# Kernel tuning notes

Measured on AMD Instinct MI355X. Metric: run time of the kernel, lower is better.

The kernel has to match this reference:

```python
import jax
import jax.numpy as jnp
from jax import lax

D_MODEL = 2048
BATCH = 1
SEQ = 8192
DEPTH = 2

GRID_W = 64
CTX_LEN = 256
EPS = 1e-6
D_FF = 5632
N_MOD = 9
N_BRANCH = 4
BR_W = 512

HG_HEADS = 4
HG_DK = 128
HG_DV = 128
HG_CHUNK = 64

RW_HEADS = 8
RW_HD = 64
RW_W = RW_HEADS * RW_HD
RW_DECAY_LORA = 64
RW_AAA_LORA = 64
RW_GN_EPS = 64e-5

NA_HEADS = 8
NA_HD = 64
NA_WIN_R = 8
NA_WIN_C = 16

WA_HEADS = 8
WA_KV_HEADS = 2
WA_HD = 64
WA_WINDOW = 128
WA_BLOCK = 128
ROPE_BASE = 10000.0

HG_SPLIT = (HG_HEADS * HG_DK,) * 3 + (HG_HEADS * HG_DV,) * 2
RW_SPLIT = (RW_W,) * 4 + (RW_DECAY_LORA,) * 2 + (RW_AAA_LORA,) * 2
NA_SPLIT = (NA_HEADS * NA_HD,) * 3
WA_SPLIT = (WA_HEADS * WA_HD, WA_KV_HEADS * WA_HD, WA_KV_HEADS * WA_HD)
RW_COLS = sum(RW_SPLIT)
MIX_SPLIT = (sum(HG_SPLIT), RW_COLS, sum(NA_SPLIT), sum(WA_SPLIT), N_BRANCH * D_MODEL)
P_TOTAL = sum(MIX_SPLIT)


def split_cols(t, widths):
    out, start = [], 0
    for w in widths:
        out.append(t[..., start:start + w])
        start += w
    return out


def rmsnorm(x, g):
    x32 = x.astype(jnp.float32)
    y = x32 * lax.rsqrt(jnp.mean(x32 * x32, axis=-1, keepdims=True) + EPS)
    return (y * g.astype(jnp.float32)).astype(x.dtype)


def modulate(x, g, shift, scale):
    return rmsnorm(x, g) * (1.0 + scale[:, None]) + shift[:, None]


def swiglu_half(x, g, shift, scale, gate, wi, wo):
    a, b = split_cols(modulate(x, g, shift, scale) @ wi, (D_FF, D_FF))
    return x + 0.5 * gate[:, None] * ((jax.nn.silu(a) * b) @ wo)


def rope_half(t, pos):
    n = t.shape[-1] // 2
    inv = ROPE_BASE ** (-jnp.arange(n, dtype=jnp.float32) / n)
    ang = pos.astype(jnp.float32)[:, None] * inv[None, :]
    cos, sin = jnp.cos(ang)[None, :, None, :], jnp.sin(ang)[None, :, None, :]
    t32 = t.astype(jnp.float32)
    t1, t2 = t32[..., :n], t32[..., n:]
    return jnp.concatenate([t1 * cos - t2 * sin, t1 * sin + t2 * cos], -1).astype(t.dtype)


def axial_rope(t, rows, cols):
    h = t.shape[-1] // 2
    return jnp.concatenate([rope_half(t[..., :h], rows), rope_half(t[..., h:], cols)], -1)


def context_attention(qc, kc, vc, sink):
    L = kc.shape[1]
    s = jnp.einsum('blkgd,bmkd->bkglm', qc, kc).astype(jnp.float32)
    if sink is not None:
        s_sink = jnp.broadcast_to(sink.astype(jnp.float32)[None, :, :, None, None], s.shape[:-1] + (1,))
        s = jnp.concatenate([s, s_sink], -1)
    p = jax.nn.softmax(s, axis=-1)[..., :L].astype(vc.dtype)
    return jnp.einsum('bkglm,bmkd->blkgd', p, vc)


def gla_chunk_scan(S0, q, logf, k, v, reverse):
    if reverse:
        q, logf, k, v = [jnp.flip(t, axis=1) for t in (q, logf, k, v)]
    B, T, H, K = q.shape
    V = v.shape[-1]
    n = T // HG_CHUNK

    def to_chunks(t):
        return t.reshape(B, n, HG_CHUNK, H, t.shape[-1]).transpose(1, 0, 3, 2, 4)

    lower = jnp.tril(jnp.ones((HG_CHUNK, HG_CHUNK), dtype=bool))[:, :, None]

    def step(S, inp):
        qc, gc, kc, vc = inp
        b = jnp.cumsum(gc, axis=2)
        diff = b[:, :, :, None, :] - b[:, :, None, :, :]
        dec = jnp.exp(jnp.where(lower, diff, -jnp.inf))
        att = jnp.einsum('bhtk,bhsk,bhtsk->bhts', qc, kc, dec)
        o = jnp.einsum('bhts,bhsv->bhtv', att, vc) + jnp.einsum('bhtk,bhkv->bhtv', qc * jnp.exp(b), S)
        b_end = b[:, :, -1]
        S = jnp.exp(b_end)[..., None] * S + jnp.einsum('bhsk,bhsv->bhkv', kc * jnp.exp(b_end[:, :, None] - b), vc)
        return S, o

    S, o = lax.scan(step, S0, tuple(to_chunks(t) for t in (q, logf, k, v)))
    o = o.transpose(1, 0, 3, 2, 4).reshape(B, T, H, V)
    if reverse:
        o = jnp.flip(o, axis=1)
    return S, o


def hgrn2_branch(u, uc, lb_logits, layer, norm_w, need_ctx):
    lbs = []
    for d in range(2):
        cum = jnp.cumsum(jax.nn.softmax(lb_logits[d].astype(jnp.float32), axis=0), axis=0)
        lbs.append(cum[layer] - cum[0])

    def prep(t):
        B, T = t.shape[:2]
        q, f_fw, f_bw, i, g = split_cols(t.astype(jnp.float32), HG_SPLIT)
        heads = lambda a: a.reshape(B, T, HG_HEADS, -1)
        gates = []
        for fr, lb in ((f_fw, lbs[0]), (f_bw, lbs[1])):
            f = lb + (1.0 - lb) * jax.nn.sigmoid(fr)
            gates.append((heads(jnp.log(f)), heads(1.0 - f)))
        return heads(q), heads(i), g, gates

    def finish(o, g, dtype):
        B, T = g.shape[:2]
        o = rmsnorm(o, norm_w.reshape(HG_HEADS, HG_DV)).reshape(B, T, -1)
        return (o * jax.nn.silu(g)).astype(dtype)

    q_l, i_l, g_l, gates_l = prep(u)
    q_c, i_c, g_c, gates_c = prep(uc)
    S0 = jnp.zeros((u.shape[0], HG_HEADS, HG_DK, HG_DV), jnp.float32)
    outs_l, outs_c = [], []
    for d, reverse in enumerate((False, True)):
        S_c, o_c = gla_chunk_scan(S0, q_c, gates_c[d][0], gates_c[d][1], i_c, reverse)
        _, o_l = gla_chunk_scan(S_c, q_l, gates_l[d][0], gates_l[d][1], i_l, reverse)
        outs_l.append(o_l)
        outs_c.append(o_c)
    y = finish(outs_l[0] + outs_l[1], g_l, u.dtype)
    yc = finish(outs_c[0] + outs_c[1], g_c, uc.dtype) if need_ctx else None
    return y, yc


def token_shift(u, taps):
    up = jnp.pad(u, ((0, 0), (1, 1), (0, 0)))
    return taps[0] * up[:, :-2] + taps[1] * up[:, 1:-1] + taps[2] * up[:, 2:]


def rwkv7_prep(t, taps, w0, w2, a0, a2, k_k, k_a):
    B, T = t.shape[:2]
    t = token_shift(t, taps).astype(jnp.float32)
    r, k, v, g, wd_f, wd_b, ad_f, ad_b = split_cols(t, RW_SPLIT)
    heads = lambda a: a.reshape(B, T, RW_HEADS, RW_HD)
    kk = heads(k * k_k)
    kk = kk * lax.rsqrt(jnp.sum(kk * kk, axis=-1, keepdims=True) + EPS)
    dirs = []
    for d, (wd, ad) in enumerate(((wd_f, ad_f), (wd_b, ad_b))):
        log_w = -jax.nn.softplus(-(w0[d] + jnp.tanh(wd) @ w2[d])) - 0.5
        a = jax.nn.sigmoid(a0[d] + ad @ a2[d])
        k_d = k * (1.0 + (a - 1.0) * k_a)
        dirs.append((heads(jnp.exp(-jnp.exp(log_w))), heads(a) * kk, heads(k_d)))
    return heads(r), kk, heads(v), jax.nn.sigmoid(g), dirs


def rwkv7_scan(S0, r, decay, kk, akk, v, kd, reverse):
    def step(S, inp):
        r_t, w_t, kk_t, akk_t, v_t, k_t = inp
        sk = jnp.einsum('bhvk,bhk->bhv', S, kk_t)
        S = S * w_t[:, :, None, :] - sk[..., None] * akk_t[:, :, None, :] + v_t[..., None] * k_t[:, :, None, :]
        return S, jnp.einsum('bhvk,bhk->bhv', S, r_t)

    xs = tuple(jnp.swapaxes(t, 0, 1) for t in (r, decay, kk, akk, v, kd))
    S, o = lax.scan(step, S0, xs, reverse=reverse)
    return S, jnp.swapaxes(o, 0, 1)


def rwkv7_finish(o, prep, r_k, ln_w, ln_b, dtype):
    r, kk, v, g, dirs = prep
    B, T = g.shape[:2]
    mu = jnp.mean(o, axis=-1, keepdims=True)
    var = jnp.mean(jnp.square(o - mu), axis=-1, keepdims=True)
    o = (o - mu) * lax.rsqrt(var + RW_GN_EPS) * ln_w.reshape(RW_HEADS, RW_HD) + ln_b.reshape(RW_HEADS, RW_HD)
    kd_sum = dirs[0][2] + dirs[1][2]
    bonus = jnp.sum(r * kd_sum * r_k, axis=-1, keepdims=True) * v
    return ((o + bonus).reshape(B, T, -1) * g).astype(dtype)


def rwkv7_branch(u, uc, taps, w0, w2, a0, a2, k_k, k_a, r_k, ln_w, ln_b, need_ctx):
    p_l = rwkv7_prep(u, taps, w0, w2, a0, a2, k_k, k_a)
    p_c = rwkv7_prep(uc, taps, w0, w2, a0, a2, k_k, k_a)
    S0 = jnp.zeros((u.shape[0], RW_HEADS, RW_HD, RW_HD), jnp.float32)
    outs_l, outs_c = [], []
    for d, reverse in enumerate((False, True)):
        dec_c, akk_c, kd_c = p_c[4][d]
        dec_l, akk_l, kd_l = p_l[4][d]
        S_c, o_c = rwkv7_scan(S0, p_c[0], dec_c, p_c[1], akk_c, p_c[2], kd_c, reverse)
        _, o_l = rwkv7_scan(S_c, p_l[0], dec_l, p_l[1], akk_l, p_l[2], kd_l, reverse)
        outs_l.append(o_l)
        outs_c.append(o_c)
    y = rwkv7_finish(outs_l[0] + outs_l[1], p_l, r_k, ln_w, ln_b, u.dtype)
    yc = rwkv7_finish(outs_c[0] + outs_c[1], p_c, r_k, ln_w, ln_b, uc.dtype) if need_ctx else None
    return y, yc


def neighborhood_attention(q, k, v, kc, vc, rpb):
    B, T, H, d = q.shape
    rows = T // GRID_W
    wr = min(NA_WIN_R, rows)
    wc = NA_WIN_C
    qg = q.reshape(B, rows, GRID_W, H, d)
    kg = k.reshape(B, rows, GRID_W, H, d)
    vg = v.reshape(B, rows, GRID_W, H, d)
    col = jnp.arange(GRID_W)
    col_idx = jnp.clip(col - wc // 2, 0, GRID_W - wc)[:, None] + jnp.arange(wc)[None, :]
    col_bias_idx = col_idx - col[:, None] + (NA_WIN_C - 1)

    def one_row(i):
        rs = jnp.clip(i - wr // 2, 0, rows - wr)
        row_bias_idx = rs + jnp.arange(wr) - i + (NA_WIN_R - 1)
        kr = lax.dynamic_slice_in_dim(kg, rs, wr, axis=1)[:, :, col_idx]
        vr = lax.dynamic_slice_in_dim(vg, rs, wr, axis=1)[:, :, col_idx]
        qi = lax.dynamic_index_in_dim(qg, i, axis=1, keepdims=False)
        bias = rpb[:, row_bias_idx[:, None, None], col_bias_idx[None]]
        s_loc = jnp.einsum('bjhd,bajchd->bhjac', qi, kr) + bias.transpose(0, 2, 1, 3)[None]
        s_ctx = jnp.einsum('bjhd,blhd->bhjl', qi, kc)
        s = jnp.concatenate([s_loc.reshape(B, H, GRID_W, wr * wc), s_ctx], -1).astype(jnp.float32)
        p = jax.nn.softmax(s, axis=-1).astype(v.dtype)
        p_loc = p[..., :wr * wc].reshape(B, H, GRID_W, wr, wc)
        return jnp.einsum('bhjac,bajchd->bjhd', p_loc, vr) + jnp.einsum('bhjl,blhd->bjhd', p[..., wr * wc:], vc)

    out = lax.map(one_row, jnp.arange(rows))
    return out.transpose(1, 0, 2, 3, 4).reshape(B, T, H, d)


def na_branch(u, uc, qn, kn, rpb, need_ctx):
    def qkv(t):
        B, T = t.shape[:2]
        q, k, v = [a.reshape(B, T, NA_HEADS, NA_HD) for a in split_cols(t, NA_SPLIT)]
        return rmsnorm(q, qn) * NA_HD ** -0.5, rmsnorm(k, kn), v

# ... rest of the reference not shown
```

## Files before the change

kernel.hip:

```cpp
#include <hip/hip_runtime.h>
#include <cstdio>
#include <cstdint>

#ifndef PROBE_MODE
#define PROBE_MODE 0
#endif
#ifndef MK_ONE_LAUNCH
#define MK_ONE_LAUNCH 1
#endif

#define LAS __attribute__((address_space(3)))
#define GAS __attribute__((address_space(1)))
typedef unsigned short bf16_t;
typedef short bf16x8 __attribute__((ext_vector_type(8)));
typedef float f32x4 __attribute__((ext_vector_type(4)));
typedef float f32x2 __attribute__((ext_vector_type(2)));
typedef unsigned u32x4 __attribute__((ext_vector_type(4)));
typedef unsigned u32x2 __attribute__((ext_vector_type(2)));

constexpr int D = 2048, SEQ = 8192, CTX = 256, MT = SEQ + CTX, DEPTH = 2, DFF = 5632, NMOD = 9, MODW = NMOD * D;
constexpr int GRID_W = 64;
constexpr int PTOT = 15360, P32W = 4864, PAW = 2304, GLW = 8192;
constexpr int HG_OFF = 0, RW_OFF = 2560, RWC = 2304;
constexpr int NCH = MT / 64;
// ... 419 lines not shown
            for (int m = 0; m < 4; ++m) { const int row = row0 + ai * HALF + m * 16;
#pragma unroll
                for (int bj = 0; bj < 2; ++bj) {
                    const u32x4 gw = *(const u32x4*)(GL + (size_t)row * GLW + 3 * D + col0 + bj * HALF);
                    const unsigned wg[4] = {gw.x, gw.y, gw.z, gw.w};
                    float o[8];
#pragma unroll
                    for (int j = 0; j < 4; ++j) {
                        o[2 * j] = acc[ai][bj][m][j >> 1][(j & 1) * 2] * __builtin_amdgcn_rcpf(1.0f + __expf(-bf2f(wg[j] & 0xffffu)));
                        o[2 * j + 1] = acc[ai][bj][m][j >> 1][(j & 1) * 2 + 1] * __builtin_amdgcn_rcpf(1.0f + __expf(-bf2f(wg[j] >> 16)));
                    }
                    u32x4 w; w.x = cvt_pk_bf16(o[0], o[1]); w.y = cvt_pk_bf16(o[2], o[3]); w.z = cvt_pk_bf16(o[4], o[5]); w.w = cvt_pk_bf16(o[6], o[7]);
                    *(u32x4*)(MG + (size_t)row * D + col0 + bj * HALF) = w; } }
    }
};
}

enum { I_X = 0, I_C, I_CTX, I_CCTX, I_ADAW, I_ADAB, I_NF1, I_NMIX, I_NF2, I_F1WI, I_F1WO, I_F2WI, I_F2WO, I_WIN, I_HGLB, I_HGNORM, I_RWSHIFT, I_RWW0, I_RWW2, I_RWA0, I_RWA2,
       I_RWKK, I_RWKA, I_RWRK, I_RWLNW, I_RWLNB, I_NAQN, I_NAKN, I_NARPB, I_WAQN, I_WAKN, I_WASINK, I_WBR, I_WOUT, N_IN };
struct Args { const float* in[N_IN]; float* out; unsigned char* ws; int ph_lo, ph_hi; };
struct Ctx {
    LAS unsigned char* lds;
    int tid, lane, wave, bid, G;
    const Args __attribute__((address_space(4)))* ka; float* out; unsigned char* ws;
};
#define WSP(T, off) ((T*)(C.ws + (off)))
__device__ __forceinline__ void relaunder(Ctx& C) {
    int t = C.tid, b = C.bid, g = C.G;
    asm volatile("" : "+v"(t), "+v"(b), "+v"(g));
    C.tid = t; C.lane = t & 63; C.wave = __builtin_amdgcn_readfirstlane(t >> 6); C.bid = __builtin_amdgcn_readfirstlane(b); C.G = __builtin_amdgcn_readfirstlane(g);
}

__device__ __forceinline__ void transpose_item(const float* W, int K, int N, bf16_t* WT, int mode, LAS float* scr, int item, int lane, int ldw = 0, int coff = 0) {
    if (ldw == 0) ldw = K;
    const int nblk = N / 32, kb = item / nblk, nb = item % nblk, k0 = 64 * kb, n0 = 32 * nb;
    int drow0 = n0;
    if (mode == 1) { const int half = n0 / DFF, j0 = n0 % DFF; drow0 = 256 * (j0 / 128) + 128 * half + (j0 % 128); }
    { const int kr = lane >> 3, n4 = lane & 7;
      f32x4 v[8];
#pragma unroll
      for (int i = 0; i < 8; ++i) v[i] = *(const f32x4*)(W + (size_t)(k0 + 8 * i + kr) * N + n0 + 4 * n4);
#pragma unroll
      for (int i = 0; i < 8; ++i)
#pragma unroll
          for (int j = 0; j < 4; ++j) scr[(8 * i + kr) * 33 + 4 * n4 + j] = v[i][j]; }
    LDS_WAIT(); asm volatile("" ::: "memory");
    const int c = lane & 7;
#pragma unroll
    for (int j = 0; j < 4; ++j) { const int n = (lane >> 3) + 8 * j; const LAS float* s = scr + (8 * c) * 33 + n;
        u32x4 o; o.x = pk2(s[0 * 33], s[1 * 33]); o.y = pk2(s[2 * 33], s[3 * 33]); o.z = pk2(s[4 * 33], s[5 * 33]); o.w = pk2(s[6 * 33], s[7 * 33]);
        *(u32x4*)(WT + (size_t)(drow0 + n) * ldw + coff + k0 + 8 * c) = o; }
    LDS_WAIT(); asm volatile("" ::: "memory");
}
__device__ __forceinline__ void phase_convert(Ctx& C, int l, int mask, int b0, int nbk) {
    LAS float* scr = (LAS float*)(C.lds + C.wave * 16384);
    const int gw = b0 * NWAVES + C.wave, NGW = nbk * NWAVES;
    constexpr int I_WI = (D / 64) * (2 * DFF / 32), I_WO = (DFF / 64) * (D / 32), I_IN = (D / 64) * (PTOT / 32), I_BR = (512 / 64) * (D / 32), I_OUT = (D / 64) * (D / 32);
    constexpr int NITEMS = 2 * I_WI + 2 * I_WO + I_IN + 4 * I_BR + I_OUT;
    for (int it = gw; it < NITEMS; it += NGW) {
        int r = it;
        if (r < I_WI) { if (mask & 1) transpose_item(C.ka->in[I_F1WI] + (size_t)l * D * 2 * DFF, D, 2 * DFF, WSP(bf16_t, OFF_WI1), 1, scr, r, C.lane); continue; } r -= I_WI;
        if (r < I_WI) { if (mask & 2) transpose_item(C.ka->in[I_F2WI] + (size_t)l * D * 2 * DFF, D, 2 * DFF, WSP(bf16_t, OFF_WI2), 1, scr, r, C.lane); continue; } r -= I_WI;
        if (r < I_WO) { if (mask & 4) transpose_item(C.ka->in[I_F1WO] + (size_t)l * DFF * D, DFF, D, WSP(bf16_t, OFF_WO1), 0, scr, r, C.lane); continue; } r -= I_WO;
        if (r < I_WO) { if (mask & 8) transpose_item(C.ka->in[I_F2WO] + (size_t)l * DFF * D, DFF, D, WSP(bf16_t, OFF_WO2), 0, scr, r, C.lane); continue; } r -= I_WO;
        if (r < I_IN) { if (mask & 16) transpose_item(C.ka->in[I_WIN] + (size_t)l * D * PTOT, D, PTOT, WSP(bf16_t, OFF_WIN), 0, scr, r, C.lane); continue; } r -= I_IN;
        if (r < 4 * I_BR) { const int g = r / I_BR; if (mask & 32) transpose_item(C.ka->in[I_WBR] + ((size_t)l * 4 + g) * 512 * D, 512, D, WSP(bf16_t, OFF_WBR), 0, scr, r % I_BR, C.lane, 4 * 512, g * 512); continue; } r -= 4 * I_BR;
        if (mask & 64) transpose_item(C.ka->in[I_WOUT] + (size_t)l * D * D, D, D, WSP(bf16_t, OFF_WOUT), 0, scr, r, C.lane);
    }
    if (!(mask & 64)) return;
    bf16_t* W2T = WSP(bf16_t, OFF_W2T);
    for (int idx = b0 * NT + C.tid; idx < 2 * 2 * 512 * 8; idx += nbk * NT) {
        const int k8 = idx & 7, col = (idx >> 3) & 511, m = (idx >> 12) & 1, d = idx >> 13;
        const float* src = (m == 0 ? C.ka->in[I_RWW2] : C.ka->in[I_RWA2]) + ((size_t)(l * 2 + d) * 64 + 8 * k8) * 512 + col;
        u32x4 w; w.x = pk2(src[0], src[512]); w.y = pk2(src[1024], src[1536]); w.z = pk2(src[2048], src[2560]); w.w = pk2(src[3072], src[3584]);
        *(u32x4*)(W2T + ((size_t)((d * 2 + m) * 512 + col) * 64 + 8 * k8)) = w;
    }
}

__device__ __forceinline__ void phase_ada_partial(Ctx& C) {
    float* modp = WSP(float, OFF_MODP);
    for (int u = C.bid; u < DEPTH * 9 * KSPLIT; u += C.G) {
        const int l = u / (9 * KSPLIT), rem = u % (9 * KSPLIT), cg = rem / KSPLIT, ks = rem % KSPLIT;
        const int col = cg * 2048 + C.tid * 4;
        const float* W = C.ka->in[I_ADAW] + (size_t)l * D * MODW;
        f32x4 a0 = {0.f, 0.f, 0.f, 0.f}, a1 = {0.f, 0.f, 0.f, 0.f};
#pragma unroll 16
        for (int i = ks * 64; i < ks * 64 + 64; ++i) {
            const float c0 = C.ka->in[I_C][i], c1 = C.ka->in[I_CCTX][i];
            const float s0 = siluf_(c0), s1 = siluf_(c1);
            const f32x4 w = *(const f32x4*)(W + (size_t)i * MODW + col);
            a0 += w * s0; a1 += w * s1;
        }
        *(f32x4*)(modp + ((size_t)(l * KSPLIT + ks) * 2 + 0) * MODW + col) = a0;
        *(f32x4*)(modp + ((size_t)(l * KSPLIT + ks) * 2 + 1) * MODW + col) = a1;
    }
}
__device__ __forceinline__ void phase_ada_reduce(Ctx& C) {
    const float* modp = WSP(float, OFF_MODP); float* mod = WSP(float, OFF_MOD);
    for (int e = C.bid * NT + C.tid; e < DEPTH * 2 * MODW; e += C.G * NT) {
        const int l = e / (2 * MODW), s = (e / MODW) % 2, j = e % MODW;
        float a = C.ka->in[I_ADAB][(size_t)l * MODW + j];
        for (int ks = 0; ks < KSPLIT; ++ks) a += modp[((size_t)(l * KSPLIT + ks) * 2 + s) * MODW + j];
        mod[e] = a;
    }
}
__device__ __forceinline__ const float* mod_ptr(Ctx& C, int l, int s, int idx) { return WSP(float, OFF_MOD) + ((size_t)(l * 2 + s) * NMOD + idx) * D; }

__device__ __forceinline__ void phase_norm(Ctx& C, int l, const float* gw  , int shift_idx, int nparts, int rows, int src) {
    const int gwv = C.bid * NWAVES + C.wave, NGW = C.G * NWAVES;
    float* X = WSP(float, OFF_X); bf16_t* H = WSP(bf16_t, OFF_H); const float* PART = WSP(float, OFF_P32);
    for (int r = gwv; r < rows; r += NGW) {
        const int s = r >= SEQ ? 1 : 0;
// ... 559 lines not shown
        for (int vb = 0; vb < 4; ++vb) {
            const int v0 = 16 * (4 * vh + vb) + 4 * qd;
            const f32x4 nw = *(const f32x4*)(C.ka->in[I_HGNORM] + l * 512 + h * 128 + v0);
            const f32x4 gv = *(const f32x4*)(P + (size_t)row * P32W + 2048 + h * 128 + v0);
            u32x2 w; w.x = pg8::cvt_pk_bf16(oT[vb][0] * rstd * nw.x * siluf_(gv.x), oT[vb][1] * rstd * nw.y * siluf_(gv.y));
            w.y = pg8::cvt_pk_bf16(oT[vb][2] * rstd * nw.z * siluf_(gv.z), oT[vb][3] * rstd * nw.w * siluf_(gv.w));
            *(u32x2*)(YB + (size_t)row * 512 + h * 128 + v0) = w;
        }
    }
}

constexpr int RW_NJOBS = 64, RW_RING = 9, RW_SLOT = 14336;
__device__ __forceinline__ void phase_rw_scan(Ctx& C, int b0, int nb) {
    float* RO2 = WSP(float, OFF_RO2);
    LAS unsigned char* slot = C.lds;
    const int lane = C.lane, wv = C.wave;
    for (int jb = b0; jb < RW_NJOBS; jb += nb) {
        const int x = jb & 7, y = jb >> 3, dh = x * 2 + (y >> 2), vs = y & 3, d = dh >> 3, h = dh & 7;
        const unsigned char* mg = C.ws + OFF_RWMG + (size_t)dh * RW_NCK * RWMG_REC;
        const unsigned char* hr = C.ws + OFF_RWH + (size_t)dh * RW_NCK * RWH_REC + (size_t)vs * 4096;
        __syncthreads();
#define RW_PIECE(cc, i) __builtin_amdgcn_global_load_lds((const unsigned*)(((i) < 10 ? mg + (size_t)(cc) * RWMG_REC + (size_t)((i) * 64 + lane) * 16 : hr + (size_t)(cc) * RWH_REC + (size_t)(((i) - 10) * 64 + lane) * 16)), \
            (LAS unsigned*)(slot + ((cc) % RW_RING) * RW_SLOT + (i) * 1024), 16, 0, 0)
        if (wv >= 1) {
#pragma unroll 1
            for (int k8 = 0; k8 < 8; ++k8) { RW_PIECE(k8, wv - 1); RW_PIECE(k8, wv + 6); } }
        f32x4 acc[4];
#pragma unroll
        for (int i = 0; i < 4; ++i) acc[i] = (f32x4){0.f, 0.f, 0.f, 0.f};
        const int vl = lane & 15, q = lane >> 4;
        struct Ops { bf16x8 g[2], m[4][2]; f32x4 h[4]; };
#define RW_LDS_LOAD(R, ck) do { const LAS unsigned char* sl_ = slot + ((ck) % RW_RING) * RW_SLOT; \
            _Pragma("unroll") for (int s2 = 0; s2 < 2; ++s2) R.g[s2] = *(const LAS bf16x8*)(sl_ + 8192 + (s2 * 64 + lane) * 16); \
            _Pragma("unroll") for (int kb = 0; kb < 4; ++kb) { R.h[kb] = *(const LAS f32x4*)(sl_ + 10240 + (kb * 64 + lane) * 16); \
                _Pragma("unroll") for (int s2 = 0; s2 < 2; ++s2) R.m[kb][s2] = *(const LAS bf16x8*)(sl_ + ((kb * 2 + s2) * 64 + lane) * 16); } } while (0)
#define RW_LOADER_STEP(ck) do { if ((ck) >= 0) { const int nn = (ck) + 8 < RW_NCK ? (ck) + 8 : RW_NCK - 1; \
                __builtin_amdgcn_global_load_lds((const unsigned*)(mg + (size_t)nn * RWMG_REC + (size_t)((wv - 1) * 64 + lane) * 16), (LAS unsigned*)(slot + (((ck) + 8) % RW_RING) * RW_SLOT + (wv - 1) * 1024), 16, 0, 0); \
                __builtin_amdgcn_global_load_lds((const unsigned*)((wv + 6) < 10 ? mg + (size_t)nn * RWMG_REC + (size_t)((wv + 6) * 64 + lane) * 16 : hr + (size_t)nn * RWH_REC + (size_t)((wv + 6 - 10) * 64 + lane) * 16), (LAS unsigned*)(slot + (((ck) + 8) % RW_RING) * RW_SLOT + (wv + 6) * 1024), 16, 0, 0); } \
            asm volatile("s_waitcnt vmcnt(12)" ::: "memory"); } while (0)
#define RW_BAR() do { asm volatile("s_waitcnt lgkmcnt(0)" ::: "memory"); __builtin_amdgcn_s_barrier(); asm volatile("" ::: "memory"); } while (0)
        if (wv >= 1) {
            RW_LOADER_STEP(-2);
            asm volatile("" ::: "memory"); __builtin_amdgcn_s_barrier(); asm volatile("" ::: "memory");
            RW_LOADER_STEP(-1);
            RW_BAR();
#pragma unroll 1
            for (int cc = 0; cc < RW_NCK; ++cc) {
                int lane = C.lane; asm volatile("" : "+v"(lane));
                RW_LOADER_STEP(cc);
                RW_BAR();
            }
        } else {
            asm volatile("" ::: "memory"); __builtin_amdgcn_s_barrier(); asm volatile("" ::: "memory");
            Ops R;
            RW_LDS_LOAD(R, 0);
            RW_BAR();
#pragma unroll 1
            for (int cc = 0; cc < RW_NCK; ++cc) {
                int lane = C.lane; asm volatile("" : "+v"(lane)); const int vl = lane & 15, q = lane >> 4;
                bf16x8 bfr[2];
                asm volatile("s_nop 7\n\ts_nop 7" ::: "memory");
#pragma unroll
                for (int s2 = 0; s2 < 2; ++s2) { u32x4 w; w.x = pg8::cvt_pk_bf16(acc[2 * s2][0], acc[2 * s2][1]); w.y = pg8::cvt_pk_bf16(acc[2 * s2][2], acc[2 * s2][3]); w.z = pg8::cvt_pk_bf16(acc[2 * s2 + 1][0], acc[2 * s2 + 1][1]); w.w = pg8::cvt_pk_bf16(acc[2 * s2 + 1][2], acc[2 * s2 + 1][3]);
                    bfr[s2] = __builtin_bit_cast(bf16x8, w); }
                const int rc = d == 0 ? (cc + RW_NCK - 16) % RW_NCK : RW_NCK - 1 - cc;
                float* rop = RO2 + ((size_t)d * MT + 16 * rc) * 512 + h * 64 + 16 * vs + vl;
                f32x4 oacc = {0.f, 0.f, 0.f, 0.f};
#pragma unroll
                for (int s2 = 0; s2 < 2; ++s2) oacc = MFMA16(R.g[s2], bfr[s2], oacc);
#pragma unroll
                for (int kb = 0; kb < 4; ++kb) acc[kb] = R.h[kb];
#pragma unroll
                for (int s2 = 0; s2 < 2; ++s2)
#pragma unroll
                    for (int kb = 0; kb < 4; ++kb) acc[kb] = MFMA16(R.m[kb][s2], bfr[s2], acc[kb]);
                __builtin_amdgcn_sched_barrier(0);
                { const int c1 = cc + 1 < RW_NCK ? cc + 1 : RW_NCK - 1; RW_LDS_LOAD(R, c1); }
#pragma unroll
                for (int reg = 0; reg < 4; ++reg) { const int i = 4 * q + reg; rop[(size_t)(d ? 15 - i : i) * 512] = oacc[reg]; }
                RW_BAR();
            }
        }
#undef RW_LDS_LOAD
#undef RW_LOADER_STEP
#undef RW_BAR
        asm volatile("s_waitcnt vmcnt(0)" ::: "memory");
#undef RW_PIECE
    }
}
__device__ __forceinline__ void phase_rw_finish(Ctx& C, int l, int w0, int nw, int rows) {
    const float* VV = WSP(float, OFF_VV); const float* GS = WSP(float, OFF_GS); const float* RO = WSP(float, OFF_RO); const float* BON = WSP(float, OFF_BON); const float* RO2 = WSP(float, OFF_RO2);
    bf16_t* YB = WSP(bf16_t, OFF_YB) + (size_t)1 * MT * 512;
    const int li = C.lane & 15, g = C.lane >> 4;
    for (int uidx = w0; uidx < rows * 2; uidx += nw) {
        const int r = uidx >> 1, h = (uidx & 1) * 4 + g, c = h * 64 + 4 * li;
        const f32x4 a0 = *(const f32x4*)(RO + (size_t)r * 512 + c), a1 = *(const f32x4*)(RO + ((size_t)MT + r) * 512 + c);
        const f32x4 b0 = *(const f32x4*)(RO2 + (size_t)r * 512 + c), b1 = *(const f32x4*)(RO2 + ((size_t)MT + r) * 512 + c);
        const f32x4 vv = *(const f32x4*)(VV + (size_t)r * 512 + c), gs = *(const f32x4*)(GS + (size_t)r * 512 + c);
        const f32x4 lw = *(const f32x4*)(C.ka->in[I_RWLNW] + l * 512 + c), lb = *(const f32x4*)(C.ka->in[I_RWLNB] + l * 512 + c);
        const float bon = BON[(size_t)r * 8 + h] + BON[((size_t)MT + r) * 8 + h];
        const f32x4 o = (a0 + a1) + (b0 + b1);
        const float mu = row16_sum((o.x + o.y) + (o.z + o.w)) * (1.0f / 64.0f);
        const f32x4 dv = o - mu;
        const float var = row16_sum((dv.x * dv.x + dv.y * dv.y) + (dv.z * dv.z + dv.w * dv.w)) * (1.0f / 64.0f);
        const float rs = rsqrtf(var + RW_GN_EPS);
        const f32x4 y = ((dv * rs) * lw + lb + vv * bon) * gs;
        uint2 w; w.x = pk2(y.x, y.y); w.y = pk2(y.z, y.w);
        *(uint2*)(YB + (size_t)r * 512 + c) = w;
    }
}

typedef float f32x4u __attribute__((ext_vector_type(4), aligned(4)));
__device__ __forceinline__ float swap32_sum(float x) { auto t = __builtin_amdgcn_permlane32_swap(__float_as_uint(x), __float_as_uint(x), false, false); return __uint_as_float(t[0]) + __uint_as_float(t[1]); }
__device__ __forceinline__ f32x16 qk_tile(const bf16_t* Kp  , const bf16x8 (&qf)[4], int r, int h) {
    f32x16 acc;
#pragma unroll
    for (int i = 0; i < 16; ++i) acc[i] = 0.f;
    const bf16_t* p = Kp + (size_t)r * PAW + 8 * h;
#pragma unroll
    for (int s = 0; s < 4; ++s) { const bf16x8 kf = *(const bf16x8*)(p + 16 * s); acc = MFMA32(kf, qf[s], acc); }
    return acc;
}
__device__ __forceinline__ void pv_tile(f32x16 (&o)[2], const bf16_t* VTp  , const f32x16& p, int r, int h) {
#pragma unroll
    for (int s = 0; s < 2; ++s) {
        u32x4 pw; pw.x = pg8::cvt_pk_bf16(p[8 * s + 0], p[8 * s + 1]); pw.y = pg8::cvt_pk_bf16(p[8 * s + 2], p[8 * s + 3]); pw.z = pg8::cvt_pk_bf16(p[8 * s + 4], p[8 * s + 5]); pw.w = pg8::cvt_pk_bf16(p[8 * s + 6], p[8 * s + 7]);
        const bf16x8 pb = __builtin_bit_cast(bf16x8, pw);
#pragma unroll
        for (int blk = 0; blk < 2; ++blk) {
            const bf16_t* vp = VTp + (size_t)(32 * blk + r) * MT + 16 * s + 4 * h;
            const u32x2 lo = *(const u32x2*)vp, hi = *(const u32x2*)(vp + 8);
            u32x4 vw; vw.x = lo.x; vw.y = lo.y; vw.z = hi.x; vw.w = hi.y;
            o[blk] = MFMA32(__builtin_bit_cast(bf16x8, vw), pb, o[blk]);
        }
// ... 131 lines not shown
        const float sk = wave_max(lane < 8 ? C.ka->in[I_WASINK][l * 8 + lane] : -1e30f);
        if (lane == 0) { float* M = WSP(float, OFF_MREF); M[0] = 8.08f * nq * nk + mb; M[1] = fmaxf(8.08f * wq * wk, sk); }
    }
}

__device__ __forceinline__ void phase_combine(Ctx& C, int row_lo, int row_hi) {
    const bf16_t* PROJ = WSP(bf16_t, OFF_P32); bf16_t* MG = WSP(bf16_t, OFF_H);
    const size_t n8 = (size_t)(row_hi - row_lo) * D / 8;
    for (size_t i = (size_t)C.bid * NT + C.tid; i < n8; i += (size_t)C.G * NT) {
        const size_t r = row_lo + i / (D / 8), c8 = i % (D / 8);
        float a[8];
#pragma unroll
        for (int j = 0; j < 8; ++j) a[j] = 0.f;
#pragma unroll
        for (int g = 0; g < 4; ++g) {
            const u32x4 w = *(const u32x4*)(PROJ + r * GLW + g * D + c8 * 8);
            a[0] += bf2f(w.x & 0xffffu); a[1] += bf2f(w.x >> 16); a[2] += bf2f(w.y & 0xffffu); a[3] += bf2f(w.y >> 16);
            a[4] += bf2f(w.z & 0xffffu); a[5] += bf2f(w.z >> 16); a[6] += bf2f(w.w & 0xffffu); a[7] += bf2f(w.w >> 16);
        }
        u32x4 o; o.x = pk2(a[0], a[1]); o.y = pk2(a[2], a[3]); o.z = pk2(a[4], a[5]); o.w = pk2(a[6], a[7]);
        *(u32x4*)(MG + r * D + c8 * 8) = o;
    }
}

constexpr int PH_PRO = 2, PH_PER_LAYER = 14, N_PHASES = PH_PRO + DEPTH * PH_PER_LAYER;

__global__ void __launch_bounds__(NT, 2) mk_fwd(Args args) {
    extern __shared__ __attribute__((aligned(16))) unsigned char lds_raw[];
    Ctx C;
    C.lds = (LAS unsigned char*)lds_raw;
    C.tid = threadIdx.x; C.lane = C.tid & 63; C.wave = __builtin_amdgcn_readfirstlane(C.tid >> 6);
    C.bid = blockIdx.x; C.G = gridDim.x;
    C.ka = (const Args __attribute__((address_space(4)))*)__builtin_amdgcn_kernarg_segment_ptr(); C.out = args.out; C.ws = args.ws;
    volatile LAS unsigned* MISC = (volatile LAS unsigned*)(C.lds + MISC_OFF);
    for (int u = C.tid; u < (LDS_BYTES - RING_BYTES) / 4; u += NT) ((LAS unsigned*)(C.lds + RING_BYTES))[u] = 0u;
    __syncthreads();
    const int lo = args.ph_lo, hi = args.ph_hi;
    XcdBarrier bar; bar.bar = WSP(unsigned, OFF_CTL) + 4096; bar.x = 0; bar.st = nullptr;
    const bool multi = (hi - lo) > 1;
    if (multi) bar = xcd_barrier_post(WSP(unsigned, OFF_CTL) + 4096, MISC + 8);
#ifndef PH_MASK
#define PH_MASK 0xFFFF
#endif
#ifndef PRO_MASK
#define PRO_MASK 3
#endif
#define IN(k) (lo <= (k) && (k) < hi)
#define LEN(j) (((PH_MASK) >> (j)) & 1)
#define SEAM(k) do { if (IN(k) && IN((k) + 1)) xcd_barrier(bar); } while (0)

    if ((PRO_MASK & 1) && IN(0)) { relaunder(C); phase_convert(C, 0, 127, C.bid, C.G); phase_ada_partial(C); } SEAM(0);
    if ((PRO_MASK & 2) && IN(1)) { relaunder(C); phase_ada_reduce(C); } SEAM(1);

#pragma unroll
    for (int l = 0; l < DEPTH; ++l) {
        const int pb = PH_PRO + l * PH_PER_LAYER;
        if (LEN(0) && IN(pb + 0)) { relaunder(C); if (l > 0) phase_convert(C, l, 127 - 21, C.bid, C.G); phase_norm(C, l, C.ka->in[I_NF1] + (size_t)l * D, 0, l > 0 ? 22 : 0, MT, l == 0 ? 1 : 0); } SEAM(pb + 0);
        if (LEN(1) && IN(pb + 1)) { relaunder(C);
            pg8::Gemm g = pg8::mkgemm(WSP(bf16_t, OFF_H), WSP(bf16_t, OFF_WI1));
            pg8::StaticOrder S; S.init(MT, 2 * DFF, C.G, C.bid);
            pg8::EpiSwiGLU E{WSP(bf16_t, OFF_G)};
            pg8::gemm_phase<pg8::EpiSwiGLU, true, true, pg8::StaticOrder, D, D, D, 0>(C.lds, g, S, E, C.tid);
            if (PROBE_MODE == 3) { pg8::gemm_phase<pg8::EpiSwiGLU, true, true, pg8::StaticOrder, D, D, D, 0>(C.lds, g, S, E, C.tid); }
        } SEAM(pb + 1);
        if (LEN(2) && IN(pb + 2)) { relaunder(C);
            { pg8::Gemm g = pg8::mkgemm(WSP(bf16_t, OFF_G), WSP(bf16_t, OFF_WO1));
              pg8::StaticOrder S; S.init(SEQ, D, C.G, C.bid);
              pg8::EpiResid<true> E{WSP(float, OFF_X), mod_ptr(C, l, 0, 2), mod_ptr(C, l, 1, 2), nullptr, l == 0 ? C.ka->in[I_X] : WSP(float, OFF_X)};
              pg8::gemm_phase<pg8::EpiResid<true>, true, true, pg8::StaticOrder, DFF, DFF, DFF, 0>(C.lds, g, S, E, C.tid); }
            { relaunder(C); pg8::Gemm g = pg8::mkgemm(WSP(bf16_t, OFF_G), WSP(bf16_t, OFF_WO1));
              pg8::SplitOrder S{SEQ / 256, D / 256, 22, C.G, C.bid};
              pg8::EpiPart<true> E{WSP(float, OFF_P32), mod_ptr(C, l, 1, 2)};
              pg8::gemm_phase<pg8::EpiPart<true>, true, true, pg8::SplitOrder, 256, DFF, DFF, 256>(C.lds, g, S, E, C.tid); }
        } SEAM(pb + 2);
        if (LEN(3) && IN(pb + 3)) { relaunder(C); phase_norm(C, l, C.ka->in[I_NMIX] + (size_t)l * D, 3, 22, MT, l == 0 ? 2 : 0); } SEAM(pb + 3);
        if (LEN(4) && IN(pb + 4)) { relaunder(C);
            pg8::Gemm g = pg8::mkgemm(WSP(bf16_t, OFF_H), WSP(bf16_t, OFF_WIN));
            pg8::StaticOrder S; S.init(MT, PTOT, C.G, C.bid);
            pg8::EpiWin E{WSP(float, OFF_P32), WSP(bf16_t, OFF_PA), WSP(bf16_t, OFF_GL), 0};
            pg8::gemm_phase<pg8::EpiWin, true, true, pg8::StaticOrder, D, D, D, 0>(C.lds, g, S, E, C.tid);
            if (PROBE_MODE == 3) { pg8::gemm_phase<pg8::EpiWin, true, true, pg8::StaticOrder, D, D, D, 0>(C.lds, g, S, E, C.tid); }
        } SEAM(pb + 4);
        if (LEN(5) && IN(pb + 5)) { relaunder(C);
            phase_rw_prep(C, l, C.bid, C.G);
            __syncthreads();
            phase_attn_prep(C, l, C.bid * NWAVES + C.wave, C.G * NWAVES);
            phase_attn_tables(C, l, C.bid * NWAVES + C.wave, C.G * NWAVES);
            if (PROBE_MODE == 1) phase_attn_tables(C, l, C.bid * NWAVES + C.wave, C.G * NWAVES);
            __syncthreads();
            phase_hg_A(C, l, C.bid, C.G);
            if (PROBE_MODE == 1) phase_hg_A(C, l, C.bid, C.G);
        } SEAM(pb + 5);
        if (LEN(6) && IN(pb + 6)) { relaunder(C);
            if (C.G >= 256) {
                if (C.bid < RW_NJOBS) phase_rw_scan(C, C.bid, RW_NJOBS);
                else { const int b = C.bid - RW_NJOBS, n = C.G - RW_NJOBS; phase_hg_B(C, b, n); phase_attn(C, l, b * NWAVES + C.wave, n * NWAVES);
                    if (l + 1 < DEPTH) { __syncthreads(); phase_convert(C, l + 1, 21, b, n); }
                    if (PROBE_MODE == 11) { phase_hg_B(C, b, n); phase_attn(C, l, b * NWAVES + C.wave, n * NWAVES); }
                    if (PROBE_MODE == 12) { phase_attn(C, l, b * NWAVES + C.wave, n * NWAVES); } if (PROBE_MODE == 13) { phase_hg_B(C, b, n); } }
            } else {
                phase_rw_scan(C, C.bid, C.G); phase_hg_B(C, C.bid, C.G); phase_attn(C, l, C.bid * NWAVES + C.wave, C.G * NWAVES);
                if (l + 1 < DEPTH) { __syncthreads(); phase_convert(C, l + 1, 21, C.bid, C.G); }
            }
        } SEAM(pb + 6);
        if (LEN(7) && IN(pb + 7)) { relaunder(C); phase_hg_C(C, l, C.bid, C.G, l == DEPTH - 1 ? SEQ / 64 : NCH); phase_rw_finish(C, l, C.bid * NWAVES + C.wave, C.G * NWAVES, l == DEPTH - 1 ? SEQ : MT);
        } SEAM(pb + 7);
        if (LEN(8) && IN(pb + 8)) { relaunder(C);
            { pg8::Gemm g = pg8::mkgemm(WSP(bf16_t, OFF_YB), WSP(bf16_t, OFF_WBR)); g.a_kgs = (size_t)MT * 512 * 2;
              pg8::StaticOrder S; S.init(SEQ, D, C.G, C.bid);
              pg8::EpiMergeF E{WSP(bf16_t, OFF_GL), WSP(bf16_t, OFF_H)};
              pg8::gemm_phase<pg8::EpiMergeF, true, true, pg8::StaticOrder, 4 * 512, 512, 4 * 512, 0, 8>(C.lds, g, S, E, C.tid);
              if (PROBE_MODE == 4) { pg8::gemm_phase<pg8::EpiMergeF, true, true, pg8::StaticOrder, 4 * 512, 512, 4 * 512, 0, 8>(C.lds, g, S, E, C.tid); } }
            if (l < DEPTH - 1) { relaunder(C);
              pg8::Gemm g = pg8::mkgemm(WSP(bf16_t, OFF_YB), WSP(bf16_t, OFF_WBR)); g.a_div = 8; g.a_gstride = (size_t)MT * 512; g.b_mod = 8; g.b_gcol = 512;
              pg8::SplitOrder S{SEQ / 256, 32, 1, C.G, C.bid};
              pg8::EpiMerge E{WSP(bf16_t, OFF_GL), WSP(bf16_t, OFF_P32)};
              pg8::gemm_phase<pg8::EpiMerge, true, true, pg8::SplitOrder, 512, 512, 4 * 512, 0>(C.lds, g, S, E, C.tid); }
        }
        if (l < DEPTH - 1) { SEAM(pb + 8); }
        if (l < DEPTH - 1) { if (LEN(9) && IN(pb + 9)) { relaunder(C); phase_combine(C, SEQ, MT); } }
        SEAM(pb + 9);
        if (LEN(10) && IN(pb + 10)) { relaunder(C);
            { pg8::Gemm g = pg8::mkgemm(WSP(bf16_t, OFF_H), WSP(bf16_t, OFF_WOUT));
              pg8::StaticOrder S; S.init(SEQ, D, C.G, C.bid);
              pg8::EpiResid<false> E{WSP(float, OFF_X), mod_ptr(C, l, 0, 5), mod_ptr(C, l, 1, 5), nullptr, WSP(float, OFF_X)};
              pg8::gemm_phase<pg8::EpiResid<false>, true, true, pg8::StaticOrder, D, D, D, 0>(C.lds, g, S, E, C.tid); }
            if (l < DEPTH - 1) { relaunder(C);
              pg8::Gemm g = pg8::mkgemm(WSP(bf16_t, OFF_H), WSP(bf16_t, OFF_WOUT));
              pg8::SplitOrder S{SEQ / 256, D / 256, 8, C.G, C.bid};
              pg8::EpiPart<false> E{WSP(float, OFF_P32), mod_ptr(C, l, 1, 5)};
              pg8::gemm_phase<pg8::EpiPart<false>, true, true, pg8::SplitOrder, 256, D, D, 256>(C.lds, g, S, E, C.tid); }
        } SEAM(pb + 10);
        if (LEN(11) && IN(pb + 11)) { relaunder(C); phase_norm(C, l, C.ka->in[I_NF2] + (size_t)l * D, 6, l < DEPTH - 1 ? 8 : 0, l == DEPTH - 1 ? SEQ : MT, 0); } SEAM(pb + 11);
        if (LEN(12) && IN(pb + 12)) { relaunder(C);
            pg8::Gemm g = pg8::mkgemm(WSP(bf16_t, OFF_H), WSP(bf16_t, OFF_WI2));
            pg8::StaticOrder S; S.init(l == DEPTH - 1 ? SEQ : MT, 2 * DFF, C.G, C.bid);
            pg8::EpiSwiGLU E{WSP(bf16_t, OFF_G)};
            pg8::gemm_phase<pg8::EpiSwiGLU, true, true, pg8::StaticOrder, D, D, D, 0>(C.lds, g, S, E, C.tid);
            if (PROBE_MODE == 3) { pg8::gemm_phase<pg8::EpiSwiGLU, true, true, pg8::StaticOrder, D, D, D, 0>(C.lds, g, S, E, C.tid); }
        } SEAM(pb + 12);
        if (LEN(13) && IN(pb + 13)) { relaunder(C);
            { pg8::Gemm g = pg8::mkgemm(WSP(bf16_t, OFF_G), WSP(bf16_t, OFF_WO2));
              pg8::StaticOrder S; S.init(SEQ, D, C.G, C.bid);
              pg8::EpiResid<true> E{WSP(float, OFF_X), mod_ptr(C, l, 0, 8), mod_ptr(C, l, 1, 8), l == DEPTH - 1 ? C.out : nullptr, WSP(float, OFF_X)};
              pg8::gemm_phase<pg8::EpiResid<true>, true, true, pg8::StaticOrder, DFF, DFF, DFF, 0>(C.lds, g, S, E, C.tid); }
            if (l < DEPTH - 1) { relaunder(C);
              pg8::Gemm g = pg8::mkgemm(WSP(bf16_t, OFF_G), WSP(bf16_t, OFF_WO2));
              pg8::SplitOrder S{SEQ / 256, D / 256, 22, C.G, C.bid};
              pg8::EpiPart<true> E{WSP(float, OFF_P32), mod_ptr(C, l, 1, 8)};
              pg8::gemm_phase<pg8::EpiPart<true>, true, true, pg8::SplitOrder, 256, DFF, DFF, 256>(C.lds, g, S, E, C.tid); }
        } SEAM(pb + 13);
    }
#undef IN
#undef SEAM
}

extern "C" void kernel_launch(void* const* d_in, const int* in_sizes, int n_in, void* d_out, int out_size, void* d_ws, size_t ws_size, hipStream_t stream) {
    static int grid = 0;
    if (grid == 0) {
        if (n_in != N_IN || out_size != SEQ * D || ws_size < WS_END) { fprintf(stderr, "kernel_launch: unexpected shapes (n_in %d out %d ws %zu)\n", n_in, out_size, ws_size); grid = -1; return; }
        int dev = 0, cus = 0;
        if (hipGetDevice(&dev) != hipSuccess || hipDeviceGetAttribute(&cus, hipDeviceAttributeMultiprocessorCount, dev) != hipSuccess) { grid = -1; return; }
        if (hipFuncSetAttribute((const void*)mk_fwd, hipFuncAttributeMaxDynamicSharedMemorySize, LDS_BYTES) != hipSuccess) { fprintf(stderr, "kernel_launch: hipFuncSetAttribute failed\n"); grid = -1; return; }
        (void)hipGetLastError();
        grid = cus;
    }
    if (grid < 0) return;
    (void)hipMemsetAsync((char*)d_ws + OFF_CTL, 0, CTL_BYTES, stream);
    Args a{};
    for (int i = 0; i < N_IN; ++i) a.in[i] = (const float*)d_in[i];
    a.out = (float*)d_out; a.ws = (unsigned char*)d_ws;
#if MK_ONE_LAUNCH
    a.ph_lo = 0; a.ph_hi = N_PHASES;
    hipLaunchKernelGGL(mk_fwd, dim3(grid), dim3(NT), LDS_BYTES, stream, a);
#else
    for (int ph = 0; ph < N_PHASES; ++ph) {
        a.ph_lo = ph; a.ph_hi = ph + 1;
        hipLaunchKernelGGL(mk_fwd, dim3(grid), dim3(NT), LDS_BYTES, stream, a);
    }
#endif
}
```

Baseline: 5.186 ms.

## Spread layer-1 weight conversion into idle tail blocks across phases and pipeline RWKV scan loads

Splits the layer-1 weight transpose/convert work into item-range quotas and schedules them on the blocks left idle after several GEMM phases (tail blocks 172+ and 188+, and the attention/HGRN blocks in the scan phase). This shortens the convert work done serially at the start of layer 1. The RWKV scan compute loop is also rewritten to double-buffer operand registers and interleave the LDS loads for the next chunk with the current chunk's MFMAs. Separately, the rw_finish phase skips the first 16 blocks for non-final layers. The new schedule only applies when the grid is exactly 256 blocks with multi-launch and depth 2, which adds scheduling complexity and register pressure.

```diff
diff --git a/kernel.hip b/kernel.hip
--- a/kernel.hip
+++ b/kernel.hip
@@ -495,12 +495,17 @@
         *(u32x4*)(WT + (size_t)(drow0 + n) * ldw + coff + k0 + 8 * c) = o; }
     LDS_WAIT(); asm volatile("" ::: "memory");
 }
-__device__ __forceinline__ void phase_convert(Ctx& C, int l, int mask, int b0, int nbk) {
+constexpr int CV_WI = (D / 64) * (2 * DFF / 32), CV_WO = (DFF / 64) * (D / 32), CV_IN = (D / 64) * (PTOT / 32), CV_BR = (512 / 64) * (D / 32), CV_OUT = (D / 64) * (D / 32);
+constexpr int CV_O_WI1 = 0, CV_O_WI2 = CV_WI, CV_O_WO1 = 2 * CV_WI, CV_O_WO2 = CV_O_WO1 + CV_WO, CV_O_IN = CV_O_WO2 + CV_WO, CV_O_BR = CV_O_IN + CV_IN, CV_O_OUT = CV_O_BR + 4 * CV_BR, CV_N = CV_O_OUT + CV_OUT;
+constexpr int CV_Q_WI1 = 68 * 8 * 16, CV_Q_IN = 84 * 8 * 16, CV_Q_WI2 = 84 * 8 * 16;
+static_assert(CV_Q_WI1 <= CV_WI && CV_Q_IN <= CV_IN && CV_Q_WI2 <= CV_WI, "quotas");
+__device__ __forceinline__ void phase_convert(Ctx& C, int l, int mask, int b0, int nbk, int it_lo = 0, int it_hi = CV_N) {
     LAS float* scr = (LAS float*)(C.lds + C.wave * 16384);
     const int gw = b0 * NWAVES + C.wave, NGW = nbk * NWAVES;
     constexpr int I_WI = (D / 64) * (2 * DFF / 32), I_WO = (DFF / 64) * (D / 32), I_IN = (D / 64) * (PTOT / 32), I_BR = (512 / 64) * (D / 32), I_OUT = (D / 64) * (D / 32);
     constexpr int NITEMS = 2 * I_WI + 2 * I_WO + I_IN + 4 * I_BR + I_OUT;
-    for (int it = gw; it < NITEMS; it += NGW) {
+    static_assert(NITEMS == CV_N && I_WI == CV_WI && I_WO == CV_WO && I_IN == CV_IN && I_BR == CV_BR, "item enumeration");
+    for (int it = it_lo + gw; it < it_hi; it += NGW) {
         int r = it;
         if (r < I_WI) { if (mask & 1) transpose_item(C.ka->in[I_F1WI] + (size_t)l * D * 2 * DFF, D, 2 * DFF, WSP(bf16_t, OFF_WI1), 1, scr, r, C.lane); continue; } r -= I_WI;
         if (r < I_WI) { if (mask & 2) transpose_item(C.ka->in[I_F2WI] + (size_t)l * D * 2 * DFF, D, 2 * DFF, WSP(bf16_t, OFF_WI2), 1, scr, r, C.lane); continue; } r -= I_WI;
@@ -1166,34 +1171,45 @@
             }
         } else {
             asm volatile("" ::: "memory"); __builtin_amdgcn_s_barrier(); asm volatile("" ::: "memory");
-            Ops R;
-            RW_LDS_LOAD(R, 0);
+            Ops RA, RB;
+            RW_LDS_LOAD(RA, 0);
             RW_BAR();
+#define RW_SB() __builtin_amdgcn_sched_barrier(0)
+#define RW_LG(s2_) *(const LAS bf16x8*)(sln_ + 8192 + ((s2_) * 64 + lane) * 16)
+#define RW_LH(kb_) *(const LAS f32x4*)(sln_ + 10240 + ((kb_) * 64 + lane) * 16)
+#define RW_LM(kb_, s2_) *(const LAS bf16x8*)(sln_ + (((kb_) * 2 + (s2_)) * 64 + lane) * 16)
+#define RW_COMPUTE(R, RN, cc_) do { \
+                bf16x8 bfr[2]; \
+                asm volatile("s_nop 7\n\ts_nop 7" ::: "memory"); \
+                _Pragma("unroll") for (int s2 = 0; s2 < 2; ++s2) { u32x4 w; w.x = pg8::cvt_pk_bf16(acc[2 * s2][0], acc[2 * s2][1]); w.y = pg8::cvt_pk_bf16(acc[2 * s2][2], acc[2 * s2][3]); w.z = pg8::cvt_pk_bf16(acc[2 * s2 + 1][0], acc[2 * s2 + 1][1]); w.w = pg8::cvt_pk_bf16(acc[2 * s2 + 1][2], acc[2 * s2 + 1][3]); \
+                    bfr[s2] = __builtin_bit_cast(bf16x8, w); } \
+                const int rc = d == 0 ? ((cc_) + RW_NCK - 16) % RW_NCK : RW_NCK - 1 - (cc_); \
+                float* rop = rop0 + (size_t)rc * (16 * 512); \
+                const LAS unsigned char* sln_ = slot + (((cc_) + 1 < RW_NCK ? (cc_) + 1 : RW_NCK - 1) % RW_RING) * RW_SLOT; \
+                f32x4 oacc = {0.f, 0.f, 0.f, 0.f}; \
+                RW_SB(); \
+                oacc = MFMA16(R.g[0], bfr[0], oacc);           RN.g[0] = RW_LG(0);    RN.g[1] = RW_LG(1);    RW_SB(); \
+                oacc = MFMA16(R.g[1], bfr[1], oacc);           RN.m[0][0] = RW_LM(0, 0); RN.m[0][1] = RW_LM(0, 1); RW_SB(); \
+                acc[0] = MFMA16(R.m[0][0], bfr[0], R.h[0]);    RN.h[0] = RW_LH(0);    RN.m[1][0] = RW_LM(1, 0); RW_SB(); \
+                acc[1] = MFMA16(R.m[1][0], bfr[0], R.h[1]);    RN.m[1][1] = RW_LM(1, 1); RN.h[1] = RW_LH(1);    RW_SB(); \
+                acc[2] = MFMA16(R.m[2][0], bfr[0], R.h[2]);    RN.m[2][0] = RW_LM(2, 0); RN.m[2][1] = RW_LM(2, 1); RW_SB(); \
+                acc[3] = MFMA16(R.m[3][0], bfr[0], R.h[3]);    RN.h[2] = RW_LH(2);    RN.m[3][0] = RW_LM(3, 0); RW_SB(); \
+                acc[0] = MFMA16(R.m[0][1], bfr[1], acc[0]);    RN.m[3][1] = RW_LM(3, 1); RN.h[3] = RW_LH(3);    RW_SB(); \
+                acc[1] = MFMA16(R.m[1][1], bfr[1], acc[1]);    rop[0] = oacc[0]; rop[rstep] = oacc[1];           RW_SB(); \
+                acc[2] = MFMA16(R.m[2][1], bfr[1], acc[2]);    rop[2 * rstep] = oacc[2]; rop[3 * rstep] = oacc[3]; RW_SB(); \
+                acc[3] = MFMA16(R.m[3][1], bfr[1], acc[3]); \
+                RW_SB(); \
+                RW_BAR(); } while (0)
+            static_assert(RW_NCK % 2 == 0, "two chunks per trip");
+            float* const rop0 = RO2 + (size_t)d * MT * 512 + (size_t)(d ? 15 - 4 * q : 4 * q) * 512 + h * 64 + 16 * vs + vl;
+            const long rstep = d ? -512 : 512;
 #pragma unroll 1
-            for (int cc = 0; cc < RW_NCK; ++cc) {
-                int lane = C.lane; asm volatile("" : "+v"(lane)); const int vl = lane & 15, q = lane >> 4;
-                bf16x8 bfr[2];
-                asm volatile("s_nop 7\n\ts_nop 7" ::: "memory");
-#pragma unroll
-                for (int s2 = 0; s2 < 2; ++s2) { u32x4 w; w.x = pg8::cvt_pk_bf16(acc[2 * s2][0], acc[2 * s2][1]); w.y = pg8::cvt_pk_bf16(acc[2 * s2][2], acc[2 * s2][3]); w.z = pg8::cvt_pk_bf16(acc[2 * s2 + 1][0], acc[2 * s2 + 1][1]); w.w = pg8::cvt_pk_bf16(acc[2 * s2 + 1][2], acc[2 * s2 + 1][3]);
-                    bfr[s2] = __builtin_bit_cast(bf16x8, w); }
-                const int rc = d == 0 ? (cc + RW_NCK - 16) % RW_NCK : RW_NCK - 1 - cc;
-                float* rop = RO2 + ((size_t)d * MT + 16 * rc) * 512 + h * 64 + 16 * vs + vl;
-                f32x4 oacc = {0.f, 0.f, 0.f, 0.f};
-#pragma unroll
-                for (int s2 = 0; s2 < 2; ++s2) oacc = MFMA16(R.g[s2], bfr[s2], oacc);
-#pragma unroll
-                for (int kb = 0; kb < 4; ++kb) acc[kb] = R.h[kb];
-#pragma unroll
-                for (int s2 = 0; s2 < 2; ++s2)
-#pragma unroll
-                    for (int kb = 0; kb < 4; ++kb) acc[kb] = MFMA16(R.m[kb][s2], bfr[s2], acc[kb]);
-                __builtin_amdgcn_sched_barrier(0);
-                { const int c1 = cc + 1 < RW_NCK ? cc + 1 : RW_NCK - 1; RW_LDS_LOAD(R, c1); }
-#pragma unroll
-                for (int reg = 0; reg < 4; ++reg) { const int i = 4 * q + reg; rop[(size_t)(d ? 15 - i : i) * 512] = oacc[reg]; }
-                RW_BAR();
-            }
+            for (int cc = 0; cc < RW_NCK; cc += 2) { RW_COMPUTE(RA, RB, cc); RW_COMPUTE(RB, RA, cc + 1); }
+#undef RW_COMPUTE
+#undef RW_SB
+#undef RW_LG
+#undef RW_LH
+#undef RW_LM
         }
 #undef RW_LDS_LOAD
 #undef RW_LOADER_STEP
@@ -1431,16 +1447,18 @@
     if ((PRO_MASK & 1) && IN(0)) { relaunder(C); phase_convert(C, 0, 127, C.bid, C.G); phase_ada_partial(C); } SEAM(0);
     if ((PRO_MASK & 2) && IN(1)) { relaunder(C); phase_ada_reduce(C); } SEAM(1);
 
+    const bool TS = (DEPTH == 2) && (C.G == 256) && multi;
 #pragma unroll
     for (int l = 0; l < DEPTH; ++l) {
         const int pb = PH_PRO + l * PH_PER_LAYER;
-        if (LEN(0) && IN(pb + 0)) { relaunder(C); if (l > 0) phase_convert(C, l, 127 - 21, C.bid, C.G); phase_norm(C, l, C.ka->in[I_NF1] + (size_t)l * D, 0, l > 0 ? 22 : 0, MT, l == 0 ? 1 : 0); } SEAM(pb + 0);
+        if (LEN(0) && IN(pb + 0)) { relaunder(C); if (l > 0) { if (TS) phase_convert(C, l, 16 | 32 | 64, C.bid, C.G, CV_O_IN + CV_Q_IN, CV_N); else phase_convert(C, l, 127 - 21, C.bid, C.G); } phase_norm(C, l, C.ka->in[I_NF1] + (size_t)l * D, 0, l > 0 ? 22 : 0, MT, l == 0 ? 1 : 0); } SEAM(pb + 0);
         if (LEN(1) && IN(pb + 1)) { relaunder(C);
             pg8::Gemm g = pg8::mkgemm(WSP(bf16_t, OFF_H), WSP(bf16_t, OFF_WI1));
             pg8::StaticOrder S; S.init(MT, 2 * DFF, C.G, C.bid);
             pg8::EpiSwiGLU E{WSP(bf16_t, OFF_G)};
             pg8::gemm_phase<pg8::EpiSwiGLU, true, true, pg8::StaticOrder, D, D, D, 0>(C.lds, g, S, E, C.tid);
             if (PROBE_MODE == 3) { pg8::gemm_phase<pg8::EpiSwiGLU, true, true, pg8::StaticOrder, D, D, D, 0>(C.lds, g, S, E, C.tid); }
+            if (TS && l == 1 && C.bid >= 172) { relaunder(C); __syncthreads(); phase_convert(C, l, 2, C.bid - 172, 84, CV_O_WI2, CV_O_WI2 + CV_Q_WI2); }
         } SEAM(pb + 1);
         if (LEN(2) && IN(pb + 2)) { relaunder(C);
             { pg8::Gemm g = pg8::mkgemm(WSP(bf16_t, OFF_G), WSP(bf16_t, OFF_WO1));
@@ -1459,6 +1477,9 @@
             pg8::EpiWin E{WSP(float, OFF_P32), WSP(bf16_t, OFF_PA), WSP(bf16_t, OFF_GL), 0};
             pg8::gemm_phase<pg8::EpiWin, true, true, pg8::StaticOrder, D, D, D, 0>(C.lds, g, S, E, C.tid);
             if (PROBE_MODE == 3) { pg8::gemm_phase<pg8::EpiWin, true, true, pg8::StaticOrder, D, D, D, 0>(C.lds, g, S, E, C.tid); }
+            if (TS && C.bid >= 188) { relaunder(C); __syncthreads();
+                if (l == 0) phase_convert(C, 1, 1, C.bid - 188, 68, CV_O_WI1, CV_O_WI1 + CV_Q_WI1);
+                else { phase_convert(C, 1, 2, C.bid - 188, 68, CV_O_WI2 + CV_Q_WI2, CV_O_WI2 + CV_WI); phase_convert(C, 1, 8, C.bid - 188, 68, CV_O_WO2, CV_O_WO2 + CV_WO); } }
         } SEAM(pb + 4);
         if (LEN(5) && IN(pb + 5)) { relaunder(C);
             phase_rw_prep(C, l, C.bid, C.G);
@@ -1474,7 +1495,9 @@
             if (C.G >= 256) {
                 if (C.bid < RW_NJOBS) phase_rw_scan(C, C.bid, RW_NJOBS);
                 else { const int b = C.bid - RW_NJOBS, n = C.G - RW_NJOBS; phase_hg_B(C, b, n); phase_attn(C, l, b * NWAVES + C.wave, n * NWAVES);
-                    if (l + 1 < DEPTH) { __syncthreads(); phase_convert(C, l + 1, 21, b, n); }
+                    if (l + 1 < DEPTH) { __syncthreads();
+                        if (TS) { phase_convert(C, l + 1, 1, b, n, CV_O_WI1 + CV_Q_WI1, CV_O_WI1 + CV_WI); phase_convert(C, l + 1, 4, b, n, CV_O_WO1, CV_O_WO1 + CV_WO); }
+                        else phase_convert(C, l + 1, 21, b, n); }
                     if (PROBE_MODE == 11) { phase_hg_B(C, b, n); phase_attn(C, l, b * NWAVES + C.wave, n * NWAVES); }
                     if (PROBE_MODE == 12) { phase_attn(C, l, b * NWAVES + C.wave, n * NWAVES); } if (PROBE_MODE == 13) { phase_hg_B(C, b, n); } }
             } else {
@@ -1482,7 +1505,9 @@
                 if (l + 1 < DEPTH) { __syncthreads(); phase_convert(C, l + 1, 21, C.bid, C.G); }
             }
         } SEAM(pb + 6);
-        if (LEN(7) && IN(pb + 7)) { relaunder(C); phase_hg_C(C, l, C.bid, C.G, l == DEPTH - 1 ? SEQ / 64 : NCH); phase_rw_finish(C, l, C.bid * NWAVES + C.wave, C.G * NWAVES, l == DEPTH - 1 ? SEQ : MT);
+        if (LEN(7) && IN(pb + 7)) { relaunder(C); phase_hg_C(C, l, C.bid, C.G, l == DEPTH - 1 ? SEQ / 64 : NCH);
+            if (l < DEPTH - 1 && C.G == 256) { if (C.bid >= 16) phase_rw_finish(C, l, (C.bid - 16) * NWAVES + C.wave, (C.G - 16) * NWAVES, MT); }
+            else phase_rw_finish(C, l, C.bid * NWAVES + C.wave, C.G * NWAVES, l == DEPTH - 1 ? SEQ : MT);
         } SEAM(pb + 7);
         if (LEN(8) && IN(pb + 8)) { relaunder(C);
             { pg8::Gemm g = pg8::mkgemm(WSP(bf16_t, OFF_YB), WSP(bf16_t, OFF_WBR)); g.a_kgs = (size_t)MT * 512 * 2;
@@ -1517,6 +1542,7 @@
             pg8::EpiSwiGLU E{WSP(bf16_t, OFF_G)};
             pg8::gemm_phase<pg8::EpiSwiGLU, true, true, pg8::StaticOrder, D, D, D, 0>(C.lds, g, S, E, C.tid);
             if (PROBE_MODE == 3) { pg8::gemm_phase<pg8::EpiSwiGLU, true, true, pg8::StaticOrder, D, D, D, 0>(C.lds, g, S, E, C.tid); }
+            if (TS && l == 0 && C.bid >= 172) { relaunder(C); __syncthreads(); phase_convert(C, 1, 16, C.bid - 172, 84, CV_O_IN, CV_O_IN + CV_Q_IN); }
         } SEAM(pb + 12);
         if (LEN(13) && IN(pb + 13)) { relaunder(C);
             { pg8::Gemm g = pg8::mkgemm(WSP(bf16_t, OFF_G), WSP(bf16_t, OFF_WO2));
```

Result: no change. 5.152 ms (-0.7%).
